# Kernel tuning notes

Hardware: AMD Instinct MI355X
Metric: run time of the kernel (lower is better)

The kernel has to match this reference:

```python
"""One layer of a bidirectional hybrid encoder trunk (Hymba-style parallel head groups).

Per layer (post-norm, DeepNorm residual scaling alpha = (2*DEPTH)**0.25):
  x <- LN1(alpha*x + W_out[ NA2D(q,k,v) ++ B * conv3(C * h) ])   parallel head groups
  x <- LN2(alpha*x + CrossAttn(x, mem))                           4-head memory read
  x <- LN3(alpha*x + ExpertChoiceMoE(x))                          16 SwiGLU experts

Inputs:  x (BATCH, SEQ, D_MODEL), mem (BATCH, 256, D_MODEL), per-layer parameters
         stacked on a leading DEPTH axis.
Output:  (BATCH, SEQ, D_MODEL).
"""
import jax, jax.numpy as jnp
from jax import lax

D_MODEL = 1024
BATCH = 1
SEQ = 16384
DEPTH = 1

GRID_W = 64
MEM_LEN = 256
HEAD_DIM = 64
NA_HEADS = 8
NA_WIDTH = NA_HEADS * HEAD_DIM
CONV_WIDTH = D_MODEL - NA_WIDTH
MIX_WIDTH = NA_WIDTH + CONV_WIDTH
CONV_K = 3
NA_WIN_ROWS = 8
NA_WIN_COLS = 16
MEM_HEADS = 4
MEM_HEAD_DIM = 128
MEM_WIDTH = MEM_HEADS * MEM_HEAD_DIM
N_EXPERTS = 16
EC_CAPACITY_FACTOR = 2
EXPERT_FF = 2048
LN_EPS = 1e-5
DN_ALPHA = (2 * DEPTH) ** 0.25
DN_BETA = (8 * DEPTH) ** -0.25


def layer_norm(x, g, b):
    xf = x.astype(jnp.float32)
    mu = jnp.mean(xf, axis=-1, keepdims=True)
    var = jnp.mean(jnp.square(xf - mu), axis=-1, keepdims=True)
    return ((xf - mu) * lax.rsqrt(var + LN_EPS)).astype(x.dtype) * g + b


def window_starts(n, win):
    return jnp.clip(jnp.arange(n) - win // 2, 0, n - win)


def neighbourhood_attention(q, k, v, rpb):
    B, S, H, Dh = q.shape
    rows = S // GRID_W
    kr = min(NA_WIN_ROWS, rows)
    kc = NA_WIN_COLS
    qg = q.reshape(B, rows, GRID_W, H, Dh)
    kg = k.reshape(B, rows, GRID_W, H, Dh)
    vg = v.reshape(B, rows, GRID_W, H, Dh)
    row_idx = window_starts(rows, kr)[:, None] + jnp.arange(kr)[None, :]
    k_rows = kg[:, row_idx]
    v_rows = vg[:, row_idx]
    scores = jnp.einsum('brqhd,brjkhd->bhrqjk', qg, k_rows,
                        preferred_element_type=jnp.float32) * (Dh ** -0.5)
    dr_idx = row_idx - jnp.arange(rows)[:, None] + (NA_WIN_ROWS - 1)
    cols = jnp.arange(GRID_W)
    dc = cols[None, :] - cols[:, None]
    dc_idx = jnp.clip(dc, -(kc - 1), kc - 1) + (kc - 1)
    c_start = window_starts(GRID_W, kc)[:, None]
    col_mask = (cols[None, :] >= c_start) & (cols[None, :] < c_start + kc)
    bias = rpb[:, dr_idx[:, None, :, None], dc_idx[None, :, None, :]]
    scores = scores + bias[None].astype(jnp.float32)
    scores = jnp.where(col_mask[:, None, :], scores, jnp.finfo(jnp.float32).min)
    probs = jax.nn.softmax(scores.reshape(B, H, rows, GRID_W, kr * GRID_W), axis=-1)
    probs = probs.reshape(B, H, rows, GRID_W, kr, GRID_W).astype(v.dtype)
    out = jnp.einsum('bhrqjk,brjkhd->brqhd', probs, v_rows)
    return out.reshape(B, S, H * Dh)


def short_conv(u, w):
    rhs = w[:, None, :].astype(u.dtype)
    return lax.conv_general_dilated(u, rhs, window_strides=(1,),
                                    padding=[(CONV_K // 2, CONV_K // 2)],
                                    dimension_numbers=('NWC', 'WIO', 'NWC'),
                                    feature_group_count=u.shape[-1])


def hybrid_mixer(x, w_in, rpb, conv_w, w_out):
    B, S, _ = x.shape
    proj = x @ w_in
    splits = [NA_WIDTH, 2 * NA_WIDTH, 3 * NA_WIDTH,
              3 * NA_WIDTH + CONV_WIDTH, 3 * NA_WIDTH + 2 * CONV_WIDTH]
    q, k, v, b_gate, c_gate, h = jnp.split(proj, splits, axis=-1)
    heads = lambda t: t.reshape(B, S, NA_HEADS, HEAD_DIM)
    y_na = neighbourhood_attention(heads(q), heads(k), heads(v), rpb)
    y_conv = b_gate * short_conv(c_gate * h, conv_w)
    return jnp.concatenate([y_na, y_conv], axis=-1) @ w_out


def memory_cross_attention(x, mem, wq, wk, wv, wo):
    B, S, _ = x.shape
    M = mem.shape[1]
    q = (x @ wq).reshape(B, S, MEM_HEADS, MEM_HEAD_DIM)
    k = (mem @ wk).reshape(B, M, MEM_HEADS, MEM_HEAD_DIM)
    v = (mem @ wv).reshape(B, M, MEM_HEADS, MEM_HEAD_DIM)
    s = jnp.einsum('bshd,bmhd->bhsm', q, k,
                   preferred_element_type=jnp.float32) * (MEM_HEAD_DIM ** -0.5)
    p = jax.nn.softmax(s, axis=-1).astype(v.dtype)
    o = jnp.einsum('bhsm,bmhd->bshd', p, v).reshape(B, S, MEM_WIDTH)
    return o @ wo


def expert_choice_moe(x, w_router, w_gate, w_up, w_down):
    B, S, D = x.shape
    cap = EC_CAPACITY_FACTOR * S // N_EXPERTS
    logits = jnp.einsum('bsd,de->bse', x, w_router, preferred_element_type=jnp.float32)
    affinity = jax.nn.softmax(logits, axis=-1)
    gates, idx = lax.top_k(jnp.swapaxes(affinity, 1, 2), cap)
    xe = jax.vmap(lambda xb, ib: xb[ib])(x, idx)
    hid = jax.nn.silu(jnp.einsum('becd,edf->becf', xe, w_gate)) * \
        jnp.einsum('becd,edf->becf', xe, w_up)
    ye = jnp.einsum('becf,efd->becd', hid, w_down) * gates[..., None].astype(x.dtype)
    scatter = lambda ib, yb: jnp.zeros((S, D), yb.dtype).at[ib.reshape(-1)].add(yb.reshape(-1, D))
    return jax.vmap(scatter)(idx, ye)


def setup_inputs(seed: int = 0) -> dict:
    key = jax.random.key(seed)
    ks = jax.random.split(key, 20)
    nrm = lambda k, shape, scale: jax.random.normal(k, shape, jnp.float32) * scale
    L = DEPTH
    return {
        "x": nrm(ks[0], (BATCH, SEQ, D_MODEL), 1.0),
        "mem": nrm(ks[1], (BATCH, MEM_LEN, D_MODEL), 1.0),
        "w_in": nrm(ks[2], (L, D_MODEL, 3 * NA_WIDTH + 3 * CONV_WIDTH), D_MODEL ** -0.5),
        "na_rpb": nrm(ks[3], (L, NA_HEADS, 2 * NA_WIN_ROWS - 1, 2 * NA_WIN_COLS - 1), 0.1),
        "conv_w": nrm(ks[4], (L, CONV_K, CONV_WIDTH), CONV_K ** -0.5),
        "w_mix_out": nrm(ks[5], (L, MIX_WIDTH, D_MODEL), MIX_WIDTH ** -0.5 * DN_BETA),
        "ln1_g": 1.0 + nrm(ks[6], (L, D_MODEL), 0.02),
        "ln1_b": nrm(ks[7], (L, D_MODEL), 0.02),
        "w_mem_q": nrm(ks[8], (L, D_MODEL, MEM_WIDTH), D_MODEL ** -0.5),
        "w_mem_k": nrm(ks[9], (L, D_MODEL, MEM_WIDTH), D_MODEL ** -0.5),
        "w_mem_v": nrm(ks[10], (L, D_MODEL, MEM_WIDTH), D_MODEL ** -0.5),
        "w_mem_out": nrm(ks[11], (L, MEM_WIDTH, D_MODEL), MEM_WIDTH ** -0.5 * DN_BETA),
        "ln2_g": 1.0 + nrm(ks[12], (L, D_MODEL), 0.02),
        "ln2_b": nrm(ks[13], (L, D_MODEL), 0.02),
        "w_router": nrm(ks[14], (L, D_MODEL, N_EXPERTS), D_MODEL ** -0.5),
        "w_exp_gate": nrm(ks[15], (L, N_EXPERTS, D_MODEL, EXPERT_FF), D_MODEL ** -0.5),
        "w_exp_up": nrm(ks[16], (L, N_EXPERTS, D_MODEL, EXPERT_FF), D_MODEL ** -0.5),
        "w_exp_down": nrm(ks[17], (L, N_EXPERTS, EXPERT_FF, D_MODEL), EXPERT_FF ** -0.5 * DN_BETA),
        "ln3_g": 1.0 + nrm(ks[18], (L, D_MODEL), 0.02),
        "ln3_b": nrm(ks[19], (L, D_MODEL), 0.02),
    }


def reference(x, mem, w_in, na_rpb, conv_w, w_mix_out, ln1_g, ln1_b,
              w_mem_q, w_mem_k, w_mem_v, w_mem_out, ln2_g, ln2_b,
              w_router, w_exp_gate, w_exp_up, w_exp_down, ln3_g, ln3_b):
    for l in range(DEPTH):
        x = layer_norm(DN_ALPHA * x + hybrid_mixer(x, w_in[l], na_rpb[l], conv_w[l], w_mix_out[l]),
                       ln1_g[l], ln1_b[l])
        x = layer_norm(DN_ALPHA * x + memory_cross_attention(x, mem, w_mem_q[l], w_mem_k[l],
                                                             w_mem_v[l], w_mem_out[l]),
                       ln2_g[l], ln2_b[l])
        x = layer_norm(DN_ALPHA * x + expert_choice_moe(x, w_router[l], w_exp_gate[l],
                                                        w_exp_up[l], w_exp_down[l]),
                       ln3_g[l], ln3_b[l])
    return x
```

## Files before the change

### kernel.hip

```cpp
#include <hip/hip_runtime.h>
#include <hip/hip_cooperative_groups.h>
#include <cstdio>
#include <cstdint>
namespace cg = cooperative_groups;

#define LAS __attribute__((address_space(3)))
typedef unsigned short bf16_t;
typedef short bf16x8 __attribute__((ext_vector_type(8)));
typedef float f32x4 __attribute__((ext_vector_type(4)));
typedef float f32x2 __attribute__((ext_vector_type(2)));
typedef unsigned u32x4 __attribute__((ext_vector_type(4)));
typedef unsigned u32x2 __attribute__((ext_vector_type(2)));
typedef __bf16 bfv2 __attribute__((ext_vector_type(2)));

constexpr int SEQ = 16384, DM = 1024, MEMLEN = 256, NEXP = 16, CAP = 2048, FF = 2048;
constexpr float ALPHA = 1.189207115002721f;
constexpr float LNEPS = 1e-5f;
constexpr size_t MiB = 1u << 20;
constexpr size_t OFF_WIN = 0, OFF_WOUT = 6 * MiB, OFF_WQ = 8 * MiB, OFF_WK = 9 * MiB, OFF_WV = 10 * MiB, OFF_WMO = 11 * MiB,
                 OFF_MEMB = 12 * MiB, OFF_KMEM = 12 * MiB + 512 * 1024, OFF_VMEMT = 12 * MiB + 768 * 1024,
                 OFF_AFFT = 13 * MiB, OFF_INV = 14 * MiB, OFF_IDX = 15 * MiB, OFF_GATE = 15 * MiB + 128 * 1024, OFF_CTL = 15 * MiB + 256 * 1024,
                 OFF_WGU = 16 * MiB, OFF_WD = 144 * MiB,
                 OFF_RA = 208 * MiB, OFF_QK = OFF_RA, OFF_VT = 240 * MiB, OFF_GT = 256 * MiB, OFF_Y = 304 * MiB, OFF_HID = OFF_RA,
                 OFF_RB = 336 * MiB,
// ... 196 lines not shown
#undef PG8_SCHED
}
}
using pg8::Unit;

struct SchedG1 {
    const char *xb, *win; char *qk, *vt, *gt; int G, c;
    __device__ __forceinline__ bool next(int i, Unit& u) const {
        const int L = i * G + c; if (L >= 768) return false;
        u.R = nullptr; u.aux = 0;
        if (L < 640) { const int pm = L / 10, pn = L % 10; u.A = xb + (size_t)pm * 256 * 2048;
            if (pn < 4) { u.B = win + (size_t)pn * 256 * 2048; u.O = qk + ((size_t)pm * 256 * 1024 + pn * 256) * 2; u.ldc = 1024; }
            else { u.B = win + (size_t)(1536 + (pn - 4) * 256) * 2048; u.O = gt + ((size_t)pm * 256 * 1536 + (pn - 4) * 256) * 2; u.ldc = 1536; } }
        else { const int v = L - 640, pmv = v >> 6, pnv = v & 63; u.A = win + (size_t)(1024 + pmv * 256) * 2048; u.B = xb + (size_t)pnv * 256 * 2048;
            u.O = vt + ((size_t)pmv * 256 * SEQ + pnv * 256) * 2; u.ldc = SEQ; }
        return true;
    }
};
struct SchedRes {
    const char *a, *b; char* z; const char* r; int K, G, c;
    __device__ __forceinline__ bool next(int i, Unit& u) const {
        const int L = i * G + c; if (L >= 256) return false;
        const int pm = L >> 2, pn = L & 3;
        u.A = a + (size_t)pm * 256 * K * 2; u.B = b + (size_t)pn * 256 * K * 2; const size_t o = ((size_t)pm * 256 * 1024 + pn * 256) * 4;
        u.O = z + o; u.R = r + o; u.ldc = 1024; u.aux = 0; return true;
    }
};
struct SchedG3 {
    const char *x1b, *wq, *wk, *wv, *memb; char *q2, *kmem, *vmemt; int G, c;
    __device__ __forceinline__ bool next(int i, Unit& u) const {
        const int L = i * G + c; if (L >= 132) return false;
        u.R = nullptr; u.aux = 0;
        if (L < 128) { const int pm = L >> 1, pn = L & 1; u.A = x1b + (size_t)pm * 256 * 2048; u.B = wq + (size_t)pn * 256 * 2048; u.O = q2 + ((size_t)pm * 256 * 512 + pn * 256) * 2; u.ldc = 512; }
        else if (L < 130) { const int pn = L - 128; u.A = memb; u.B = wk + (size_t)pn * 256 * 2048; u.O = kmem + (size_t)pn * 256 * 2; u.ldc = 512; }
        else { const int pm = L - 130; u.A = wv + (size_t)pm * 256 * 2048; u.B = memb; u.O = vmemt + (size_t)pm * 256 * 256 * 2; u.ldc = 256; }
        return true;
    }
};
struct SchedG5 {
    const char *xe, *wgu; char* hid; int G, c;
    __device__ __forceinline__ bool next(int i, Unit& u) const {
        const int L = i * G + c; if (L >= 2048) return false;
        const int e = L >> 7, pm = (L >> 4) & 7, pn = L & 15;
        u.A = xe + (size_t)(e * CAP + pm * 256) * 2048; u.B = wgu + (size_t)(e * 4096 + pn * 256) * 2048;
        u.O = hid + ((size_t)(e * CAP + pm * 256) * FF + pn * 128) * 2; u.R = nullptr; u.ldc = FF; u.aux = 0; return true;
    }
};
struct SchedG6 {
    const char *hid, *wd; char* ye; int G, c;
    __device__ __forceinline__ bool next(int i, Unit& u) const {
        const int L = i * G + c; if (L >= 512) return false;
        const int e = L >> 5, pm = (L >> 2) & 7, pn = L & 3;
        u.A = hid + (size_t)(e * CAP + pm * 256) * 4096; u.B = wd + (size_t)(e * 1024 + pn * 256) * 4096;
        u.O = ye + ((size_t)(e * CAP + pm * 256) * 1024 + pn * 256) * 2; u.R = nullptr; u.ldc = 1024; u.aux = e * CAP + pm * 256; return true;
    }
};

__device__ __forceinline__ void tr_item(const float* __restrict__ src, int ldsrc, int k0, int n0, bf16_t* __restrict__ dst_row0, int lddst, LAS float* scr, int lane) {
    const int g = lane >> 4, l15 = lane & 15;
    f32x4 v[16];
    const float* sp = src + (size_t)(k0 + g) * ldsrc + n0 + 4 * l15;
#pragma unroll
    for (int i = 0; i < 16; ++i) v[i] = __builtin_nontemporal_load((const f32x4*)(sp + (size_t)(4 * i) * ldsrc));
#pragma unroll
    for (int i = 0; i < 16; ++i) {
        LAS float* p = scr + (4 * i + g) * 65 + 4 * l15;
        p[0] = v[i][0]; p[1] = v[i][1]; p[2] = v[i][2]; p[3] = v[i][3];
    }
    asm volatile("s_waitcnt lgkmcnt(0)" ::: "memory");
    const int c = lane & 7;
#pragma unroll
    for (int jj = 0; jj < 8; ++jj) {
        const int n = (lane >> 3) + 8 * jj;
        const LAS float* s = scr + (8 * c) * 65 + n;
        u32x4 o; o.x = pk2(s[0], s[65]); o.y = pk2(s[130], s[195]); o.z = pk2(s[260], s[325]); o.w = pk2(s[390], s[455]);
        *(u32x4*)(dst_row0 + (size_t)n * lddst + k0 + 8 * c) = o;
    }
    asm volatile("s_waitcnt lgkmcnt(0)" ::: "memory");
}
__device__ __forceinline__ void tr_matrix_item(const float* W, int K, int N, bf16_t* WT, int item, LAS float* scr, int lane) {
    const int nb = N / 64, kb = item / nb, n0 = (item % nb) * 64;
    tr_item(W, N, kb * 64, n0, WT + (size_t)n0 * K, K, scr, lane);
}
__device__ __forceinline__ void phase_convert(const Params& p, LAS unsigned char* lds, int gw, int NGW, int gtid, int NT, int wave, int lane) {
    unsigned char* ws = p.ws;
    LAS float* scr = (LAS float*)(lds + wave * 16640);
    constexpr int I_WIN = 16 * 48, I_WOUT = 256, I_WQ = 128, I_WMO = 128, I_EG = 8192, I_ED = 8192;
    constexpr int NITEMS = I_WIN + I_WOUT + 3 * I_WQ + I_WMO + 2 * I_EG + I_ED;
    for (int it = gw; it < NITEMS; it += NGW) {
        int r = it;
        if (r < I_WIN) { tr_matrix_item(p.w_in, 1024, 3072, (bf16_t*)(ws + OFF_WIN), r, scr, lane); continue; } r -= I_WIN;
        if (r < I_WOUT) { tr_matrix_item(p.w_out, 1024, 1024, (bf16_t*)(ws + OFF_WOUT), r, scr, lane); continue; } r -= I_WOUT;
        if (r < I_WQ) { tr_matrix_item(p.wq, 1024, 512, (bf16_t*)(ws + OFF_WQ), r, scr, lane); continue; } r -= I_WQ;
        if (r < I_WQ) { tr_matrix_item(p.wk, 1024, 512, (bf16_t*)(ws + OFF_WK), r, scr, lane); continue; } r -= I_WQ;
        if (r < I_WQ) { tr_matrix_item(p.wv, 1024, 512, (bf16_t*)(ws + OFF_WV), r, scr, lane); continue; } r -= I_WQ;
        if (r < I_WMO) { tr_matrix_item(p.wmo, 512, 1024, (bf16_t*)(ws + OFF_WMO), r, scr, lane); continue; } r -= I_WMO;
        if (r < 2 * I_EG) {
            const int up = r >= I_EG; if (up) r -= I_EG;
            const int e = r >> 9, q = r & 511, kb = q >> 5, n0 = (q & 31) * 64;
            const float* src = (up ? p.weu : p.weg) + (size_t)e * 1024 * 2048;
            bf16_t* dst = (bf16_t*)(ws + OFF_WGU) + ((size_t)e * 4096 + (n0 >> 7) * 256 + (n0 & 127) + (up ? 128 : 0)) * 1024;
            tr_item(src, 2048, kb * 64, n0, dst, 1024, scr, lane); continue;
        }
        r -= 2 * I_EG;
        { const int e = r >> 9, q = r & 511;
          tr_matrix_item(p.wed + (size_t)e * 2048 * 1024, 2048, 1024, (bf16_t*)(ws + OFF_WD) + (size_t)e * 1024 * 2048, q, scr, lane); }
    }
    constexpr int NX = SEQ * DM / 8, NM = MEMLEN * DM / 8;
    for (int it = gtid; it < NX + NM; it += NT) {
        const float* s; bf16_t* d;
        if (it < NX) { s = p.x + (size_t)it * 8; d = (bf16_t*)(ws + OFF_XB) + (size_t)it * 8; }
        else { s = p.mem + (size_t)(it - NX) * 8; d = (bf16_t*)(ws + OFF_MEMB) + (size_t)(it - NX) * 8; }
        const f32x4 a = *(const f32x4*)s, b = *(const f32x4*)(s + 4);
        u32x4 o; o.x = pk2(a[0], a[1]); o.y = pk2(a[2], a[3]); o.z = pk2(b[0], b[1]); o.w = pk2(b[2], b[3]);
        *(u32x4*)d = o;
    }
}

template <int DH, bool IS_NA>
__device__ __forceinline__ void attn_unit(const bf16_t* __restrict__ Qrow, const bf16_t* __restrict__ Kmat, int kld, const bf16_t* __restrict__ VT, int vld,
                                          int key0, int kstride, bf16_t* __restrict__ Orow, float scale, int lane,
                                          const LAS float* rpbh, int dr0, int qc, int cb) {
    constexpr int KS = DH / 32, MT = DH / 16;
    const int i = lane & 15, g = lane >> 4;
    bf16x8 qf[KS];
#pragma unroll
    for (int s = 0; s < KS; ++s) qf[s] = *(const bf16x8*)(Qrow + 32 * s + 8 * g);
    f32x4 sc[8][2];
    const int krow = 8 * (i >> 2) + (i & 3);
    bf16x8 kf[2][2][KS];
    const char* kb = (const char*)Kmat;
    const unsigned klane = (unsigned)((key0 + krow) * kld + 8 * g) * 2u;
    { unsigned kl = klane; asm volatile("" : "+v"(kl));
#pragma unroll
      for (int t = 0; t < 2; ++t)
#pragma unroll
        for (int s = 0; s < KS; ++s) kf[0][t][s] = *(const bf16x8*)(kb + (kl + (unsigned)((4 * t) * kld + 32 * s) * 2u)); }
#pragma unroll
    for (int j = 0; j < 8; ++j) {
        if (j < 7) {
            unsigned kl = klane; asm volatile("" : "+v"(kl));
#pragma unroll
            for (int t = 0; t < 2; ++t)
#pragma unroll
                for (int s = 0; s < KS; ++s) kf[(j + 1) & 1][t][s] = *(const bf16x8*)(kb + (kl + (unsigned)(((j + 1) * kstride + 4 * t) * kld + 32 * s) * 2u));
        }
#pragma unroll
        for (int t = 0; t < 2; ++t) {
            f32x4 a = {0.f, 0.f, 0.f, 0.f};
#pragma unroll
            for (int s = 0; s < KS; ++s) a = __builtin_amdgcn_mfma_f32_16x16x32_bf16(kf[j & 1][t][s], qf[s], a, 0, 0, 0);
            sc[j][t] = a;
        }
        __builtin_amdgcn_sched_barrier(0);
    }
    const int cs = min(max(qc - 8, 0), 48);
    float mx = -1e30f;
#pragma unroll
    for (int j = 0; j < 8; ++j)
#pragma unroll
        for (int t = 0; t < 2; ++t)
#pragma unroll
            for (int jj = 0; jj < 4; ++jj) {
                float v = sc[j][t][jj] * scale;
                if (IS_NA) {
                    const int kc = cb + 8 * g + 4 * t + jj;
                    const bool valid = (kc >= cs) && (kc < cs + 16);
                    const int dc = min(max(kc - qc + 15, 0), 30);
                    v += rpbh[(dr0 + j) * 31 + dc];
                    v = valid ? v : -1e30f;
                }
                sc[j][t][jj] = v; mx = fmaxf(mx, v);
            }
    mx = fmaxf(mx, __shfl_xor(mx, 16)); mx = fmaxf(mx, __shfl_xor(mx, 32));
    float l = 0.f;
#pragma unroll
    for (int j = 0; j < 8; ++j)
#pragma unroll
        for (int t = 0; t < 2; ++t)
#pragma unroll
            for (int jj = 0; jj < 4; ++jj) { const float pv = __expf(sc[j][t][jj] - mx); sc[j][t][jj] = pv; l += pv; }
    l += __shfl_xor(l, 16); l += __shfl_xor(l, 32);
    f32x4 o[MT];
#pragma unroll
    for (int mt = 0; mt < MT; ++mt) o[mt] = (f32x4){0.f, 0.f, 0.f, 0.f};
    bf16x8 vf[2][MT];
    const char* vb = (const char*)VT;
    const unsigned vlane = (unsigned)(i * vld + key0 + 8 * g) * 2u;
    { unsigned vl = vlane; asm volatile("" : "+v"(vl));
#pragma unroll
      for (int mt = 0; mt < MT; ++mt) vf[0][mt] = *(const bf16x8*)(vb + (vl + (unsigned)(16 * mt * vld) * 2u)); }
#pragma unroll
    for (int j = 0; j < 8; ++j) {
        if (j < 7) {
            unsigned vl = vlane; asm volatile("" : "+v"(vl));
#pragma unroll
            for (int mt = 0; mt < MT; ++mt) vf[(j + 1) & 1][mt] = *(const bf16x8*)(vb + (vl + (unsigned)(16 * mt * vld + (j + 1) * kstride) * 2u));
        }
        u32x4 pw; pw.x = pk2(sc[j][0][0], sc[j][0][1]); pw.y = pk2(sc[j][0][2], sc[j][0][3]); pw.z = pk2(sc[j][1][0], sc[j][1][1]); pw.w = pk2(sc[j][1][2], sc[j][1][3]);
        const bf16x8 pf = __builtin_bit_cast(bf16x8, pw);
#pragma unroll
        for (int mt = 0; mt < MT; ++mt) o[mt] = __builtin_amdgcn_mfma_f32_16x16x32_bf16(vf[j & 1][mt], pf, o[mt], 0, 0, 0);
        __builtin_amdgcn_sched_barrier(0);
    }
    const float inv = 1.f / l;
#pragma unroll
    for (int mt = 0; mt < MT; ++mt) {
        u32x2 w; w.x = pk2(o[mt][0] * inv, o[mt][1] * inv); w.y = pk2(o[mt][2] * inv, o[mt][3] * inv);
        *(u32x2*)(Orow + 16 * mt + 4 * g) = w;
    }
}

__device__ __forceinline__ void phase_mixer(const Params& p, LAS unsigned char* lds, int gw, int NGW, int gtid, int NT, int lane) {
    unsigned char* ws = p.ws;
    LAS float* rpbl = (LAS float*)lds;
    for (int i = threadIdx.x; i < 8 * 15 * 31; i += blockDim.x) rpbl[i] = p.rpb[i];
    __syncthreads();
    const bf16_t* QK = (const bf16_t*)(ws + OFF_QK); const bf16_t* VT = (const bf16_t*)(ws + OFF_VT); const bf16_t* GT = (const bf16_t*)(ws + OFF_GT);
    bf16_t* Y = (bf16_t*)(ws + OFF_Y);
    for (int u = gw; u < (SEQ / 16) * 8; u += NGW) {
        const int tb = u >> 3, h = u & 7, r = tb >> 2, qb = tb & 3;
        const int wr0 = min(max(r - 4, 0), 248);
        const int cb = (qb == 0) ? 0 : (qb == 1) ? 8 : (qb == 2) ? 24 : 32;
        const int qc = qb * 16 + (lane & 15), tq = r * 64 + qc;
        attn_unit<64, true>(QK + (size_t)tq * 1024 + h * 64, QK + 512 + h * 64, 1024, VT + (size_t)h * 64 * SEQ, SEQ, wr0 * 64 + cb, 64,
                            Y + (size_t)tq * 1024 + h * 64, 0.125f, lane, rpbl + h * 465, wr0 - r + 7, qc, cb);
    }
    for (int it = gtid; it < SEQ * 64; it += NT) {
        const int t = it >> 6, c8 = (it & 63) * 8;
        float accv[8];
#pragma unroll
        for (int e = 0; e < 8; ++e) accv[e] = 0.f;
#pragma unroll
        for (int dt = 0; dt < 3; ++dt) {
            const int tt = t + dt - 1;
            if (tt >= 0 && tt < SEQ) {
                const u32x4 cg4 = *(const u32x4*)(GT + (size_t)tt * 1536 + 512 + c8), h4 = *(const u32x4*)(GT + (size_t)tt * 1536 + 1024 + c8);
                const f32x4 w0 = *(const f32x4*)(p.conv_w + dt * 512 + c8), w1 = *(const f32x4*)(p.conv_w + dt * 512 + c8 + 4);
                accv[0] += w0[0] * bflo(cg4.x) * bflo(h4.x); accv[1] += w0[1] * bfhi(cg4.x) * bfhi(h4.x);
                accv[2] += w0[2] * bflo(cg4.y) * bflo(h4.y); accv[3] += w0[3] * bfhi(cg4.y) * bfhi(h4.y);
                accv[4] += w1[0] * bflo(cg4.z) * bflo(h4.z); accv[5] += w1[1] * bfhi(cg4.z) * bfhi(h4.z);
                accv[6] += w1[2] * bflo(cg4.w) * bflo(h4.w); accv[7] += w1[3] * bfhi(cg4.w) * bfhi(h4.w);
            }
        }
        const u32x4 b4 = *(const u32x4*)(GT + (size_t)t * 1536 + c8);
        u32x4 o;
        o.x = pk2(accv[0] * bflo(b4.x), accv[1] * bfhi(b4.x)); o.y = pk2(accv[2] * bflo(b4.y), accv[3] * bfhi(b4.y));
        o.z = pk2(accv[4] * bflo(b4.z), accv[5] * bfhi(b4.z)); o.w = pk2(accv[6] * bflo(b4.w), accv[7] * bfhi(b4.w));
        *(u32x4*)(Y + (size_t)t * 1024 + 512 + c8) = o;
    }
}

__device__ __forceinline__ void phase_xattn(const Params& p, int gw, int NGW, int lane) {
    unsigned char* ws = p.ws;
    const bf16_t* Q2 = (const bf16_t*)(ws + OFF_Q2); const bf16_t* KM = (const bf16_t*)(ws + OFF_KMEM); const bf16_t* VM = (const bf16_t*)(ws + OFF_VMEMT);
    bf16_t* O = (bf16_t*)(ws + OFF_O);
    for (int u = gw; u < (SEQ / 16) * 4; u += NGW) {
        const int tb = u >> 2, h = u & 3, tq = tb * 16 + (lane & 15);
        attn_unit<128, false>(Q2 + (size_t)tq * 512 + h * 128, KM + h * 128, 512, VM + (size_t)h * 128 * 256, 256, 0, 32,
                              O + (size_t)tq * 512 + h * 128, 0.08838834764831845f, lane, nullptr, 0, 0, 0);
    }
}

__device__ __forceinline__ void ln_row(f32x4 (&v)[4], const float* __restrict__ gm, const float* __restrict__ bt, int lane) {
    float s = 0.f;
#pragma unroll
    for (int j = 0; j < 4; ++j) s += (v[j][0] + v[j][1]) + (v[j][2] + v[j][3]);
    const float mean = wave_sum(s) * (1.f / DM);
    float s2 = 0.f;
#pragma unroll
    for (int j = 0; j < 4; ++j) { v[j] = v[j] - mean; s2 += (v[j][0] * v[j][0] + v[j][1] * v[j][1]) + (v[j][2] * v[j][2] + v[j][3] * v[j][3]); }
    const float rstd = 1.f / sqrtf(wave_sum(s2) * (1.f / DM) + LNEPS);
#pragma unroll
    for (int j = 0; j < 4; ++j) {
        const f32x4 g4 = *(const f32x4*)(gm + 4 * lane + 256 * j), b4 = *(const f32x4*)(bt + 4 * lane + 256 * j);
        v[j] = v[j] * rstd * g4 + b4;
    }
}
__device__ __forceinline__ void store_row_bf16(bf16_t* row, const f32x4 (&v)[4], int lane) {
#pragma unroll
    for (int j = 0; j < 4; ++j) { u32x2 w; w.x = pk2(v[j][0], v[j][1]); w.y = pk2(v[j][2], v[j][3]); *(u32x2*)(row + 4 * lane + 256 * j) = w; }
}
__device__ __forceinline__ void phase_ln1(const Params& p, int gw, int NGW, int lane) {
    float* Z = (float*)(p.ws + OFF_RB); bf16_t* XB = (bf16_t*)(p.ws + OFF_XB);
    for (int row = gw; row < SEQ; row += NGW) {
        float* zr = Z + (size_t)row * DM; f32x4 v[4];
#pragma unroll
        for (int j = 0; j < 4; ++j) v[j] = *(const f32x4*)(zr + 4 * lane + 256 * j);
        ln_row(v, p.ln1g, p.ln1b, lane);
#pragma unroll
        for (int j = 0; j < 4; ++j) *(f32x4*)(zr + 4 * lane + 256 * j) = v[j];
        store_row_bf16(XB + (size_t)row * DM, v, lane);
    }
}
__device__ __forceinline__ void phase_ln2_router(const Params& p, LAS unsigned char* lds, int gw, int NGW, int lane) {
    LAS float* wT = (LAS float*)lds;
    for (int i = threadIdx.x; i < DM * NEXP; i += blockDim.x) wT[(i & 15) * DM + (i >> 4)] = p.w_router[i];
    __syncthreads();
    float* Z = p.out; bf16_t* XB = (bf16_t*)(p.ws + OFF_X2B); float* affT = (float*)(p.ws + OFF_AFFT);
    for (int row = gw; row < SEQ; row += NGW) {
        float* zr = Z + (size_t)row * DM; f32x4 v[4];
#pragma unroll
        for (int j = 0; j < 4; ++j) v[j] = *(const f32x4*)(zr + 4 * lane + 256 * j);
        ln_row(v, p.ln2g, p.ln2b, lane);
#pragma unroll
        for (int j = 0; j < 4; ++j) *(f32x4*)(zr + 4 * lane + 256 * j) = v[j];
        store_row_bf16(XB + (size_t)row * DM, v, lane);
        float lg[NEXP];
#pragma unroll
        for (int e = 0; e < NEXP; ++e) {
            float a = 0.f;
#pragma unroll
            for (int j = 0; j < 4; ++j) { const f32x4 w = *(const LAS f32x4*)(wT + e * DM + 4 * lane + 256 * j); a += (v[j][0] * w[0] + v[j][1] * w[1]) + (v[j][2] * w[2] + v[j][3] * w[3]); }
            lg[e] = wave_sum(a);
            __builtin_amdgcn_sched_barrier(0);
        }
        float mx = lg[0];
#pragma unroll
        for (int e = 1; e < NEXP; ++e) mx = fmaxf(mx, lg[e]);
        float sum = 0.f;
#pragma unroll
        for (int e = 0; e < NEXP; ++e) { lg[e] = expf(lg[e] - mx); sum += lg[e]; }
        float mine = 0.f;
#pragma unroll
        for (int e = 0; e < NEXP; ++e) mine = (lane == e) ? lg[e] : mine;
        if (lane < NEXP) affT[(size_t)lane * SEQ + row] = mine / sum;
    }
}
__device__ __forceinline__ void phase_final(const Params& p, int gw, int NGW, int lane) {
    float* Z = p.out; const bf16_t* YE = (const bf16_t*)(p.ws + OFF_RB); const int* inv = (const int*)(p.ws + OFF_INV); const float* gate = (const float*)(p.ws + OFF_GATE);
    for (int row = gw; row < SEQ; row += NGW) {
        float* zr = Z + (size_t)row * DM; f32x4 v[4];
#pragma unroll
        for (int j = 0; j < 4; ++j) v[j] = *(const f32x4*)(zr + 4 * lane + 256 * j) * ALPHA;
        const int myinv = (lane < NEXP) ? inv[(size_t)row * NEXP + lane] : -1;
        const float mygate = (myinv >= 0) ? gate[lane * CAP + myinv] : 0.f;
#pragma unroll
        for (int e = 0; e < NEXP; ++e) {
            const int slot = __builtin_amdgcn_readlane(myinv, e);
            if (slot >= 0) {
                const float gt = __builtin_bit_cast(float, __builtin_amdgcn_readlane(__builtin_bit_cast(int, mygate), e));
                const bf16_t* yr = YE + (size_t)(e * CAP + slot) * DM;
#pragma unroll
// ... 114 lines not shown
#pragma unroll
        for (unsigned j = 0; j < 16; ++j) { const unsigned c = xb_ld(&bar[XB_XCNT(j)]); sum += c; cnt += (c > 0u) ? 1u : 0u; mine = (j == x) ? c : mine; }
        if (sum == G) break;
        __builtin_amdgcn_s_sleep(1);
        if ((++sp & 255u) == 0u) { if (xb_ld(&bar[XB_TMO])) break; if (sp > XB_SPIN_CAP) { atomicAdd(&bar[XB_TMO], 1u); break; } }
    }
    nloc = mine > 0u ? mine : 1u; nx = cnt > 0u ? cnt : 1u;
}
__device__ __forceinline__ void xcd_barrier(const XcdBarrier& b) {
    asm volatile("s_waitcnt vmcnt(0)" ::: "memory");
    __syncthreads();
    if (threadIdx.x == 0) {
        unsigned* bar = b.bar;
        __builtin_amdgcn_s_waitcnt(0);
        unsigned nloc = b.st[0], nx = b.st[1];
        if (nloc == 0u) { xcd_barrier_complete(bar, b.x, nloc, nx); b.st[0] = nloc; b.st[1] = nx; }
        const unsigned old = xb_add(&bar[XB_XSUB(b.x)], 1u);
        const unsigned gen = old / nloc;
        if (old + 1u == (gen + 1u) * nloc) {
            __builtin_amdgcn_fence(__ATOMIC_RELEASE, "agent");
            asm volatile("s_waitcnt vmcnt(0)" ::: "memory");
            const unsigned og = xb_add(&bar[XB_TOP], 1u);
            const unsigned tg = og / nx;
            if (og + 1u == (tg + 1u) * nx) xb_add(&bar[XB_TOPGEN], 1u);
            else XB_SPIN(xb_ld(&bar[XB_TOPGEN]) == tg, bar);
            __builtin_amdgcn_fence(__ATOMIC_ACQUIRE, "agent");
            xb_add(&bar[XB_XGEN(b.x)], 1u);
            asm volatile("s_waitcnt vmcnt(0)" ::: "memory");
        } else {
            XB_SPIN(xb_ld(&bar[XB_XGEN(b.x)]) == gen, bar);
            __builtin_amdgcn_fence(__ATOMIC_ACQUIRE, "agent");
            asm volatile("s_waitcnt vmcnt(0)" ::: "memory");
        }
    }
    __syncthreads();
}

#ifndef PHMASK
#define PHMASK 0xFFFF
#endif
#ifndef DUPMASK
#define DUPMASK 0
#endif
#ifndef XSYNC
#define XSYNC 0
#endif
#define PH(n) if ((PHMASK >> (n)) & 1)
#define DUP(n) if ((DUPMASK >> (n)) & 1)
__global__ void __launch_bounds__(512, 2) fwd_megakernel(Params p_arg) {
    const Params& p = *(const Params*)__builtin_amdgcn_kernarg_segment_ptr();
    extern __shared__ __attribute__((aligned(16))) unsigned char shm[];
    LAS unsigned char* lds = (LAS unsigned char*)shm;
    cg::grid_group grid = cg::this_grid();
    volatile LAS unsigned* xst = (volatile LAS unsigned*)(lds + LDS_BYTES - 16);
    if (threadIdx.x == 0) { xst[0] = 0u; xst[1] = 0u; }
    __syncthreads();
    (void)xcd_barrier_post((unsigned*)(p.ws + OFF_CTL), xst);
#define XBAR() do { XcdBarrier _b; _b.bar = (unsigned*)(p.ws + OFF_CTL); _b.x = xb_xcc_id(); _b.st = (volatile LAS unsigned*)(lds + LDS_BYTES - 16); xcd_barrier(_b); } while (0)
    if (p.ws == nullptr) grid.sync();
    const int tid = threadIdx.x, lane = tid & 63, wave = __builtin_amdgcn_readfirstlane(tid >> 6);
    const int G = gridDim.x, c = blockIdx.x;
    const int gw = c * 8 + wave, NGW = G * 8, gtid = c * 512 + tid, NT = G * 512;
    unsigned char* ws = p.ws;

    PH(0) phase_convert(p, lds, gw, NGW, gtid, NT, wave, lane);
    DUP(0) phase_convert(p, lds, gw, NGW, gtid, NT, wave, lane);
    XBAR();
    PH(1) { SchedG1 S{(const char*)(ws + OFF_XB), (const char*)(ws + OFF_WIN), (char*)(ws + OFF_QK), (char*)(ws + OFF_VT), (char*)(ws + OFF_GT), G, c};
      pg8::gemm_phase(lds, 1024, S, pg8::EpiBf16{}); }
    DUP(1) { SchedG1 S{(const char*)(ws + OFF_XB), (const char*)(ws + OFF_WIN), (char*)(ws + OFF_QK), (char*)(ws + OFF_VT), (char*)(ws + OFF_GT), G, c};
      pg8::gemm_phase(lds, 1024, S, pg8::EpiBf16{}); }
    XBAR();
    PH(2) phase_mixer(p, lds, gw, NGW, gtid, NT, lane);
    DUP(2) phase_mixer(p, lds, gw, NGW, gtid, NT, lane);
    XBAR();
    PH(3) { SchedRes S{(const char*)(ws + OFF_Y), (const char*)(ws + OFF_WOUT), (char*)(ws + OFF_RB), (const char*)p.x, 1024, G, c};
      pg8::gemm_phase(lds, 1024, S, pg8::EpiRes{}); }
    DUP(3) { SchedRes S{(const char*)(ws + OFF_Y), (const char*)(ws + OFF_WOUT), (char*)(ws + OFF_RB), (const char*)p.x, 1024, G, c};
      pg8::gemm_phase(lds, 1024, S, pg8::EpiRes{}); }
    XBAR();
    PH(4) phase_ln1(p, gw, NGW, lane);
    DUP(4) phase_ln1(p, gw, NGW, lane);
    XBAR();
    PH(5) { SchedG3 S{(const char*)(ws + OFF_XB), (const char*)(ws + OFF_WQ), (const char*)(ws + OFF_WK), (const char*)(ws + OFF_WV), (const char*)(ws + OFF_MEMB),
                (char*)(ws + OFF_Q2), (char*)(ws + OFF_KMEM), (char*)(ws + OFF_VMEMT), G, c};
      pg8::gemm_phase(lds, 1024, S, pg8::EpiBf16{}); }
    DUP(5) { SchedG3 S{(const char*)(ws + OFF_XB), (const char*)(ws + OFF_WQ), (const char*)(ws + OFF_WK), (const char*)(ws + OFF_WV), (const char*)(ws + OFF_MEMB),
                (char*)(ws + OFF_Q2), (char*)(ws + OFF_KMEM), (char*)(ws + OFF_VMEMT), G, c};
      pg8::gemm_phase(lds, 1024, S, pg8::EpiBf16{}); }
    XBAR();
    PH(6) phase_xattn(p, gw, NGW, lane);
    DUP(6) phase_xattn(p, gw, NGW, lane);
    XBAR();
    PH(7) { SchedRes S{(const char*)(ws + OFF_O), (const char*)(ws + OFF_WMO), (char*)p.out, (const char*)(ws + OFF_RB), 512, G, c};
      pg8::gemm_phase(lds, 512, S, pg8::EpiRes{}); }
    DUP(7) { SchedRes S{(const char*)(ws + OFF_O), (const char*)(ws + OFF_WMO), (char*)p.out, (const char*)(ws + OFF_RB), 512, G, c};
      pg8::gemm_phase(lds, 512, S, pg8::EpiRes{}); }
    XBAR();
    PH(8) phase_ln2_router(p, lds, gw, NGW, lane);
    DUP(8) phase_ln2_router(p, lds, gw, NGW, lane);
    XBAR();
    PH(9) if (c < NEXP) phase_topk(p, lds, c);
    DUP(9) if (c < NEXP) phase_topk(p, lds, c);
    XBAR();
    PH(10) phase_gather(p, gw, NGW, lane);
    DUP(10) phase_gather(p, gw, NGW, lane);
    XBAR();
    PH(11) { SchedG5 S{(const char*)(ws + OFF_RB), (const char*)(ws + OFF_WGU), (char*)(ws + OFF_HID), G, c};
      pg8::gemm_phase(lds, 1024, S, pg8::EpiSwiGLU{}); }
    DUP(11) { SchedG5 S{(const char*)(ws + OFF_RB), (const char*)(ws + OFF_WGU), (char*)(ws + OFF_HID), G, c};
      pg8::gemm_phase(lds, 1024, S, pg8::EpiSwiGLU{}); }
    XBAR();
    PH(12) { SchedG6 S{(const char*)(ws + OFF_HID), (const char*)(ws + OFF_WD), (char*)(ws + OFF_RB), G, c};
      pg8::gemm_phase(lds, 2048, S, pg8::EpiBf16{}); }
    DUP(12) { SchedG6 S{(const char*)(ws + OFF_HID), (const char*)(ws + OFF_WD), (char*)(ws + OFF_RB), G, c};
      pg8::gemm_phase(lds, 2048, S, pg8::EpiBf16{}); }
    XBAR();
    for (int _x = 0; _x < XSYNC; ++_x) XBAR();
    PH(13) phase_final(p, gw, NGW, lane);
    DUP(13) phase_final(p, gw, NGW, lane);
}

extern "C" void kernel_launch(void* const* d_in, const int* in_sizes, int n_in, void* d_out, int out_size, void* d_ws, size_t ws_size, hipStream_t stream) {
    static int grid_blocks = 0;
    if (grid_blocks == 0) {
        if (n_in != 20 || out_size != SEQ * DM || ws_size < WS_END) { fprintf(stderr, "kernel_launch: unexpected shapes (n_in %d, out %d, ws %zu)\n", n_in, out_size, ws_size); grid_blocks = -1; return; }
        int dev = 0, cus = 0, per_cu = 0;
        hipGetDevice(&dev);
        hipDeviceGetAttribute(&cus, hipDeviceAttributeMultiprocessorCount, dev);
        if (hipFuncSetAttribute((const void*)fwd_megakernel, hipFuncAttributeMaxDynamicSharedMemorySize, LDS_BYTES) != hipSuccess) { fprintf(stderr, "kernel_launch: hipFuncSetAttribute failed\n"); grid_blocks = -1; return; }
        if (hipOccupancyMaxActiveBlocksPerMultiprocessor(&per_cu, (const void*)fwd_megakernel, 512, LDS_BYTES) != hipSuccess || per_cu < 1) per_cu = 1;
        (void)hipGetLastError();
        grid_blocks = cus * per_cu;
    }
    if (grid_blocks < 0) return;
    if (hipMemsetAsync((char*)d_ws + OFF_CTL, 0, XCD_BAR_WORDS * 4, stream) != hipSuccess) { fprintf(stderr, "kernel_launch: memset failed\n"); return; }
    Params p{};
    const float** f = (const float**)&p;
    for (int i = 0; i < 20; ++i) f[i] = (const float*)d_in[i];
    p.out = (float*)d_out; p.ws = (unsigned char*)d_ws;
    void* args[] = {&p};
    hipError_t e = hipLaunchCooperativeKernel((const void*)fwd_megakernel, dim3(grid_blocks), dim3(512), args, LDS_BYTES, stream);
    if (e != hipSuccess) fprintf(stderr, "cooperative launch failed: %s (grid %d)\n", hipGetErrorString(e), grid_blocks);
}
```

Measured before the change: 1.156 ms.

## Spread expert weight conversion across idle phases and stage cross-attn K/V in LDS

Splits expert weight transposition/conversion into chunks. One chunk stays in the initial convert phase, and the others run on blocks left idle during the Q/K/V GEMM phase (blocks beyond 132) and the top-k phase (blocks beyond 16). This moves conversion work off the critical path. Memory cross-attention now loads each head's K and V once into LDS per block and reads fragments from there, instead of re-reading them from global memory per wave. Attention fragment loads are regrouped into larger batches, and neighbourhood-attention work is remapped per block and head. The DUP variants for phases 5 and 9 are removed, and the new layout adds an LDS dependency and assumptions about grid size.

New measurement: 1.068 ms. 1.08x faster.

```diff
diff --git a/kernel.hip b/kernel.hip
--- a/kernel.hip
+++ b/kernel.hip
@@ -302,19 +302,12 @@
     const int nb = N / 64, kb = item / nb, n0 = (item % nb) * 64;
     tr_item(W, N, kb * 64, n0, WT + (size_t)n0 * K, K, scr, lane);
 }
-__device__ __forceinline__ void phase_convert(const Params& p, LAS unsigned char* lds, int gw, int NGW, int gtid, int NT, int wave, int lane) {
+__device__ __forceinline__ void convert_expert_items(const Params& p, LAS unsigned char* lds, int lo, int hi, int w, int nw, int wave, int lane) {
     unsigned char* ws = p.ws;
     LAS float* scr = (LAS float*)(lds + wave * 16640);
-    constexpr int I_WIN = 16 * 48, I_WOUT = 256, I_WQ = 128, I_WMO = 128, I_EG = 8192, I_ED = 8192;
-    constexpr int NITEMS = I_WIN + I_WOUT + 3 * I_WQ + I_WMO + 2 * I_EG + I_ED;
-    for (int it = gw; it < NITEMS; it += NGW) {
+    constexpr int I_EG = 8192;
+    for (int it = lo + w; it < hi; it += nw) {
         int r = it;
-        if (r < I_WIN) { tr_matrix_item(p.w_in, 1024, 3072, (bf16_t*)(ws + OFF_WIN), r, scr, lane); continue; } r -= I_WIN;
-        if (r < I_WOUT) { tr_matrix_item(p.w_out, 1024, 1024, (bf16_t*)(ws + OFF_WOUT), r, scr, lane); continue; } r -= I_WOUT;
-        if (r < I_WQ) { tr_matrix_item(p.wq, 1024, 512, (bf16_t*)(ws + OFF_WQ), r, scr, lane); continue; } r -= I_WQ;
-        if (r < I_WQ) { tr_matrix_item(p.wk, 1024, 512, (bf16_t*)(ws + OFF_WK), r, scr, lane); continue; } r -= I_WQ;
-        if (r < I_WQ) { tr_matrix_item(p.wv, 1024, 512, (bf16_t*)(ws + OFF_WV), r, scr, lane); continue; } r -= I_WQ;
-        if (r < I_WMO) { tr_matrix_item(p.wmo, 512, 1024, (bf16_t*)(ws + OFF_WMO), r, scr, lane); continue; } r -= I_WMO;
         if (r < 2 * I_EG) {
             const int up = r >= I_EG; if (up) r -= I_EG;
             const int e = r >> 9, q = r & 511, kb = q >> 5, n0 = (q & 31) * 64;
@@ -326,6 +319,22 @@
         { const int e = r >> 9, q = r & 511;
           tr_matrix_item(p.wed + (size_t)e * 2048 * 1024, 2048, 1024, (bf16_t*)(ws + OFF_WD) + (size_t)e * 1024 * 2048, q, scr, lane); }
     }
+}
+constexpr int CONV_E1 = 16384, CONV_E2 = 20480, CONV_E3 = 24576;
+__device__ __forceinline__ void phase_convert(const Params& p, LAS unsigned char* lds, int gw, int NGW, int gtid, int NT, int wave, int lane) {
+    unsigned char* ws = p.ws;
+    LAS float* scr = (LAS float*)(lds + wave * 16640);
+    constexpr int I_WIN = 16 * 48, I_WOUT = 256, I_WQ = 128, I_WMO = 128;
+    constexpr int NITEMS = I_WIN + I_WOUT + 3 * I_WQ + I_WMO;
+    for (int it = gw; it < NITEMS; it += NGW) {
+        int r = it;
+        if (r < I_WIN) { tr_matrix_item(p.w_in, 1024, 3072, (bf16_t*)(ws + OFF_WIN), r, scr, lane); continue; } r -= I_WIN;
+        if (r < I_WOUT) { tr_matrix_item(p.w_out, 1024, 1024, (bf16_t*)(ws + OFF_WOUT), r, scr, lane); continue; } r -= I_WOUT;
+        if (r < I_WQ) { tr_matrix_item(p.wq, 1024, 512, (bf16_t*)(ws + OFF_WQ), r, scr, lane); continue; } r -= I_WQ;
+        if (r < I_WQ) { tr_matrix_item(p.wk, 1024, 512, (bf16_t*)(ws + OFF_WK), r, scr, lane); continue; } r -= I_WQ;
+        if (r < I_WQ) { tr_matrix_item(p.wv, 1024, 512, (bf16_t*)(ws + OFF_WV), r, scr, lane); continue; } r -= I_WQ;
+        tr_matrix_item(p.wmo, 512, 1024, (bf16_t*)(ws + OFF_WMO), r, scr, lane);
+    }
     constexpr int NX = SEQ * DM / 8, NM = MEMLEN * DM / 8;
     for (int it = gtid; it < NX + NM; it += NT) {
         const float* s; bf16_t* d;
@@ -335,12 +344,14 @@
         u32x4 o; o.x = pk2(a[0], a[1]); o.y = pk2(a[2], a[3]); o.z = pk2(b[0], b[1]); o.w = pk2(b[2], b[3]);
         *(u32x4*)d = o;
     }
-}
-
-template <int DH, bool IS_NA>
+    convert_expert_items(p, lds, 0, CONV_E1, (gw + 1536) % NGW, NGW, wave, lane);
+}
+
+template <int DH, bool IS_NA, bool KV_LDS>
 __device__ __forceinline__ void attn_unit(const bf16_t* __restrict__ Qrow, const bf16_t* __restrict__ Kmat, int kld, const bf16_t* __restrict__ VT, int vld,
                                           int key0, int kstride, bf16_t* __restrict__ Orow, float scale, int lane,
-                                          const LAS float* rpbh, int dr0, int qc, int cb) {
+                                          const LAS float* rpbh, int dr0, int qc, int cb, const LAS char* klds = nullptr, const LAS char* vlds = nullptr) {
+    constexpr int KP = 272, VP = 528;
     constexpr int KS = DH / 32, MT = DH / 16;
     const int i = lane & 15, g = lane >> 4;
     bf16x8 qf[KS];
@@ -348,32 +359,45 @@
     for (int s = 0; s < KS; ++s) qf[s] = *(const bf16x8*)(Qrow + 32 * s + 8 * g);
     f32x4 sc[8][2];
     const int krow = 8 * (i >> 2) + (i & 3);
-    bf16x8 kf[2][2][KS];
+    constexpr int GB = (DH == 64) ? 8 : 4;
     const char* kb = (const char*)Kmat;
     const unsigned klane = (unsigned)((key0 + krow) * kld + 8 * g) * 2u;
-    { unsigned kl = klane; asm volatile("" : "+v"(kl));
-#pragma unroll
-      for (int t = 0; t < 2; ++t)
-#pragma unroll
-        for (int s = 0; s < KS; ++s) kf[0][t][s] = *(const bf16x8*)(kb + (kl + (unsigned)((4 * t) * kld + 32 * s) * 2u)); }
-#pragma unroll
-    for (int j = 0; j < 8; ++j) {
-        if (j < 7) {
-            unsigned kl = klane; asm volatile("" : "+v"(kl));
+#pragma unroll
+    for (int j0 = 0; j0 < 8; j0 += GB) {
+        bf16x8 kf[GB][2][KS];
+        unsigned kl = klane; asm volatile("" : "+v"(kl));
+#pragma unroll
+        for (int jb = 0; jb < GB; ++jb)
 #pragma unroll
             for (int t = 0; t < 2; ++t)
 #pragma unroll
-                for (int s = 0; s < KS; ++s) kf[(j + 1) & 1][t][s] = *(const bf16x8*)(kb + (kl + (unsigned)(((j + 1) * kstride + 4 * t) * kld + 32 * s) * 2u));
-        }
-#pragma unroll
-        for (int t = 0; t < 2; ++t) {
-            f32x4 a = {0.f, 0.f, 0.f, 0.f};
-#pragma unroll
-            for (int s = 0; s < KS; ++s) a = __builtin_amdgcn_mfma_f32_16x16x32_bf16(kf[j & 1][t][s], qf[s], a, 0, 0, 0);
-            sc[j][t] = a;
-        }
+                for (int s = 0; s < KS; ++s) {
+                    if (KV_LDS) kf[jb][t][s] = *(const LAS bf16x8*)(klds + (i * KP + 16 * g) + ((32 * (j0 + jb) + 16 * t) * KP + 64 * s));
+                    else kf[jb][t][s] = *(const bf16x8*)(kb + (kl + (unsigned)(((j0 + jb) * kstride + 4 * t) * kld + 32 * s) * 2u));
+                }
+#pragma unroll
+        for (int jb = 0; jb < GB; ++jb)
+#pragma unroll
+            for (int t = 0; t < 2; ++t) {
+                f32x4 a = {0.f, 0.f, 0.f, 0.f};
+#pragma unroll
+                for (int s = 0; s < KS; ++s) a = __builtin_amdgcn_mfma_f32_16x16x32_bf16(kf[jb][t][s], qf[s], a, 0, 0, 0);
+                sc[j0 + jb][t] = a;
+            }
         __builtin_amdgcn_sched_barrier(0);
     }
+    const char* vb = (const char*)VT;
+    const unsigned vlane = (unsigned)(i * vld + key0 + 8 * g) * 2u;
+    bf16x8 vf[GB][MT];
+    { unsigned vl = vlane; asm volatile("" : "+v"(vl));
+#pragma unroll
+      for (int jb = 0; jb < GB; ++jb)
+#pragma unroll
+        for (int mt = 0; mt < MT; ++mt) {
+            if (KV_LDS) vf[jb][mt] = *(const LAS bf16x8*)(vlds + (i * VP + 16 * g) + (16 * mt * VP + 64 * jb));
+            else vf[jb][mt] = *(const bf16x8*)(vb + (vl + (unsigned)(16 * mt * vld + jb * kstride) * 2u));
+        } }
+    __builtin_amdgcn_sched_barrier(0);
     const int cs = min(max(qc - 8, 0), 48);
     float mx = -1e30f;
 #pragma unroll
@@ -404,23 +428,26 @@
     f32x4 o[MT];
 #pragma unroll
     for (int mt = 0; mt < MT; ++mt) o[mt] = (f32x4){0.f, 0.f, 0.f, 0.f};
-    bf16x8 vf[2][MT];
-    const char* vb = (const char*)VT;
-    const unsigned vlane = (unsigned)(i * vld + key0 + 8 * g) * 2u;
-    { unsigned vl = vlane; asm volatile("" : "+v"(vl));
-#pragma unroll
-      for (int mt = 0; mt < MT; ++mt) vf[0][mt] = *(const bf16x8*)(vb + (vl + (unsigned)(16 * mt * vld) * 2u)); }
-#pragma unroll
-    for (int j = 0; j < 8; ++j) {
-        if (j < 7) {
+#pragma unroll
+    for (int j0 = 0; j0 < 8; j0 += GB) {
+        if (j0 > 0) {
             unsigned vl = vlane; asm volatile("" : "+v"(vl));
 #pragma unroll
-            for (int mt = 0; mt < MT; ++mt) vf[(j + 1) & 1][mt] = *(const bf16x8*)(vb + (vl + (unsigned)(16 * mt * vld + (j + 1) * kstride) * 2u));
+            for (int jb = 0; jb < GB; ++jb)
+#pragma unroll
+                for (int mt = 0; mt < MT; ++mt) {
+                    if (KV_LDS) vf[jb][mt] = *(const LAS bf16x8*)(vlds + (i * VP + 16 * g) + (16 * mt * VP + 64 * (j0 + jb)));
+                    else vf[jb][mt] = *(const bf16x8*)(vb + (vl + (unsigned)(16 * mt * vld + (j0 + jb) * kstride) * 2u));
+                }
         }
-        u32x4 pw; pw.x = pk2(sc[j][0][0], sc[j][0][1]); pw.y = pk2(sc[j][0][2], sc[j][0][3]); pw.z = pk2(sc[j][1][0], sc[j][1][1]); pw.w = pk2(sc[j][1][2], sc[j][1][3]);
-        const bf16x8 pf = __builtin_bit_cast(bf16x8, pw);
-#pragma unroll
-        for (int mt = 0; mt < MT; ++mt) o[mt] = __builtin_amdgcn_mfma_f32_16x16x32_bf16(vf[j & 1][mt], pf, o[mt], 0, 0, 0);
+#pragma unroll
+        for (int jb = 0; jb < GB; ++jb) {
+            const int j = j0 + jb;
+            u32x4 pw; pw.x = pk2(sc[j][0][0], sc[j][0][1]); pw.y = pk2(sc[j][0][2], sc[j][0][3]); pw.z = pk2(sc[j][1][0], sc[j][1][1]); pw.w = pk2(sc[j][1][2], sc[j][1][3]);
+            const bf16x8 pf = __builtin_bit_cast(bf16x8, pw);
+#pragma unroll
+            for (int mt = 0; mt < MT; ++mt) o[mt] = __builtin_amdgcn_mfma_f32_16x16x32_bf16(vf[jb][mt], pf, o[mt], 0, 0, 0);
+        }
         __builtin_amdgcn_sched_barrier(0);
     }
     const float inv = 1.f / l;
@@ -438,14 +465,15 @@
     __syncthreads();
     const bf16_t* QK = (const bf16_t*)(ws + OFF_QK); const bf16_t* VT = (const bf16_t*)(ws + OFF_VT); const bf16_t* GT = (const bf16_t*)(ws + OFF_GT);
     bf16_t* Y = (bf16_t*)(ws + OFF_Y);
-    for (int u = gw; u < (SEQ / 16) * 8; u += NGW) {
-        const int tb = u >> 3, h = u & 7, r = tb >> 2, qb = tb & 3;
+    { const int c = blockIdx.x, G = gridDim.x, wave = __builtin_amdgcn_readfirstlane(threadIdx.x >> 6), h = c & 7;
+      for (int rp = c >> 3; rp < 128; rp += (G >> 3)) {
+        const int r = 2 * rp + (wave >> 2), qb = wave & 3;
         const int wr0 = min(max(r - 4, 0), 248);
         const int cb = (qb == 0) ? 0 : (qb == 1) ? 8 : (qb == 2) ? 24 : 32;
         const int qc = qb * 16 + (lane & 15), tq = r * 64 + qc;
-        attn_unit<64, true>(QK + (size_t)tq * 1024 + h * 64, QK + 512 + h * 64, 1024, VT + (size_t)h * 64 * SEQ, SEQ, wr0 * 64 + cb, 64,
+        attn_unit<64, true, false>(QK + (size_t)tq * 1024 + h * 64, QK + 512 + h * 64, 1024, VT + (size_t)h * 64 * SEQ, SEQ, wr0 * 64 + cb, 64,
                             Y + (size_t)tq * 1024 + h * 64, 0.125f, lane, rpbl + h * 465, wr0 - r + 7, qc, cb);
-    }
+      } }
     for (int it = gtid; it < SEQ * 64; it += NT) {
         const int t = it >> 6, c8 = (it & 63) * 8;
         float accv[8];
@@ -471,14 +499,27 @@
     }
 }
 
-__device__ __forceinline__ void phase_xattn(const Params& p, int gw, int NGW, int lane) {
+__device__ __forceinline__ void phase_xattn(const Params& p, LAS unsigned char* lds, int lane) {
     unsigned char* ws = p.ws;
     const bf16_t* Q2 = (const bf16_t*)(ws + OFF_Q2); const bf16_t* KM = (const bf16_t*)(ws + OFF_KMEM); const bf16_t* VM = (const bf16_t*)(ws + OFF_VMEMT);
     bf16_t* O = (bf16_t*)(ws + OFF_O);
-    for (int u = gw; u < (SEQ / 16) * 4; u += NGW) {
-        const int tb = u >> 2, h = u & 3, tq = tb * 16 + (lane & 15);
-        attn_unit<128, false>(Q2 + (size_t)tq * 512 + h * 128, KM + h * 128, 512, VM + (size_t)h * 128 * 256, 256, 0, 32,
-                              O + (size_t)tq * 512 + h * 128, 0.08838834764831845f, lane, nullptr, 0, 0, 0);
+    const int c = blockIdx.x, G = gridDim.x, tid = threadIdx.x, wave = __builtin_amdgcn_readfirstlane(tid >> 6), h = c & 3;
+    LAS char* kl = (LAS char*)lds; LAS char* vl = (LAS char*)lds + 256 * 272;
+#pragma unroll
+    for (int ps = 0; ps < 8; ++ps) {
+        const int key = ps * 32 + (tid >> 4), ch = tid & 15;
+        const int kk = key & 31, slot = (key & ~31) + 16 * ((kk >> 2) & 1) + 4 * (kk >> 3) + (kk & 3);
+        const u32x4 kv = *(const u32x4*)(KM + (size_t)key * 512 + h * 128 + ch * 8);
+        *(LAS u32x4*)(kl + slot * 272 + ch * 16) = kv;
+        const int d = ps * 16 + (tid >> 5), ch2 = tid & 31;
+        const u32x4 vv = *(const u32x4*)(VM + (size_t)(h * 128 + d) * 256 + ch2 * 8);
+        *(LAS u32x4*)(vl + d * 528 + ch2 * 16) = vv;
+    }
+    __syncthreads();
+    for (int tb = (c >> 2) * 8 + wave; tb < SEQ / 16; tb += (G >> 2) * 8) {
+        const int tq = tb * 16 + (lane & 15);
+        attn_unit<128, false, true>(Q2 + (size_t)tq * 512 + h * 128, KM + h * 128, 512, VM + (size_t)h * 128 * 256, 256, 0, 32,
+                              O + (size_t)tq * 512 + h * 128, 0.08838834764831845f, lane, nullptr, 0, 0, 0, kl, vl);
     }
 }
 
@@ -759,15 +800,13 @@
     PH(4) phase_ln1(p, gw, NGW, lane);
     DUP(4) phase_ln1(p, gw, NGW, lane);
     XBAR();
-    PH(5) { SchedG3 S{(const char*)(ws + OFF_XB), (const char*)(ws + OFF_WQ), (const char*)(ws + OFF_WK), (const char*)(ws + OFF_WV), (const char*)(ws + OFF_MEMB),
+    PH(5) { if (c < 132) { SchedG3 S{(const char*)(ws + OFF_XB), (const char*)(ws + OFF_WQ), (const char*)(ws + OFF_WK), (const char*)(ws + OFF_WV), (const char*)(ws + OFF_MEMB),
                 (char*)(ws + OFF_Q2), (char*)(ws + OFF_KMEM), (char*)(ws + OFF_VMEMT), G, c};
       pg8::gemm_phase(lds, 1024, S, pg8::EpiBf16{}); }
-    DUP(5) { SchedG3 S{(const char*)(ws + OFF_XB), (const char*)(ws + OFF_WQ), (const char*)(ws + OFF_WK), (const char*)(ws + OFF_WV), (const char*)(ws + OFF_MEMB),
-                (char*)(ws + OFF_Q2), (char*)(ws + OFF_KMEM), (char*)(ws + OFF_VMEMT), G, c};
-      pg8::gemm_phase(lds, 1024, S, pg8::EpiBf16{}); }
-    XBAR();
-    PH(6) phase_xattn(p, gw, NGW, lane);
-    DUP(6) phase_xattn(p, gw, NGW, lane);
+      else convert_expert_items(p, lds, CONV_E1, CONV_E2, (c - 132) * 8 + wave, (G - 132) * 8, wave, lane); }
+    XBAR();
+    PH(6) phase_xattn(p, lds, lane);
+    DUP(6) phase_xattn(p, lds, lane);
     XBAR();
     PH(7) { SchedRes S{(const char*)(ws + OFF_O), (const char*)(ws + OFF_WMO), (char*)p.out, (const char*)(ws + OFF_RB), 512, G, c};
       pg8::gemm_phase(lds, 512, S, pg8::EpiRes{}); }
@@ -777,8 +816,7 @@
     PH(8) phase_ln2_router(p, lds, gw, NGW, lane);
     DUP(8) phase_ln2_router(p, lds, gw, NGW, lane);
     XBAR();
-    PH(9) if (c < NEXP) phase_topk(p, lds, c);
-    DUP(9) if (c < NEXP) phase_topk(p, lds, c);
+    PH(9) { if (c < NEXP) phase_topk(p, lds, c); else convert_expert_items(p, lds, CONV_E2, CONV_E3, (c - NEXP) * 8 + wave, (G - NEXP) * 8, wave, lane); }
     XBAR();
     PH(10) phase_gather(p, gw, NGW, lane);
     DUP(10) phase_gather(p, gw, NGW, lane);
```
